# Kernel tuning notes

Measured on AMD Instinct MI355X. Metric: run time of the kernel, lower is better.

The kernel has to match this reference:

```python
"""Hybrid bidirectional encoder trunk: DEPTH layers, each with Hymba-style parallel head groups.

Each layer: a sandwich-normed token-mixing sub-layer followed by a sandwich-normed channel-mixing sub-layer.
  token mixer = one combined input projection whose columns are partitioned into
    group A: bidirectional gated DeltaNet (8 heads x 128, centred width-3 depthwise conv + SiLU on q/k/v,
             L2-normed q/k, per-head decay g = -exp(A_log) * softplus(a + dt_bias), write strength beta = sigmoid(b),
             one chunked scan per direction with separate decay/beta parameters, directions summed,
             per-head gated RMSNorm with an output gate silu(z))
    group B: short gated convolution (8 channel groups x 128): y = B * conv3(C * x), centred width-3 depthwise conv,
             per-group RMSNorm
  group outputs concatenated -> one output projection.
  channel mixer = SwiGLU MLP with a centred width-3 depthwise conv on the gate branch before the activation.
Inputs : x_prompt (BATCH, SEQ, D_MODEL), x_sample (DEC_BATCH, DEC_SEQ, D_MODEL), per-layer weights stacked on a leading DEPTH axis.
Outputs: (y_prompt (BATCH, SEQ, D_MODEL), y_sample (DEC_BATCH, DEC_SEQ, D_MODEL)).
"""
import jax, jax.numpy as jnp
from jax import lax
import numpy as np

D_MODEL = 2048
BATCH = 2
SEQ = 8192
DEPTH = 4
DEC_BATCH = 2
DEC_SEQ = 16384

MIX_DIM = D_MODEL
DN_HEADS = 8
DN_HEAD_DIM = 128
DN_DIM = DN_HEADS * DN_HEAD_DIM
SC_GROUPS = 8
SC_DIM = MIX_DIM - DN_DIM
SC_GROUP_DIM = SC_DIM // SC_GROUPS
CONV_WIDTH = 3
CHUNK = 64
D_FF = 5632
N_GATE_COLS = 4 * DN_HEADS
IN_COLS = 3 * DN_DIM + DN_DIM + N_GATE_COLS + 3 * SC_DIM
NORM_EPS = 1e-6
L2_EPS = 1e-6


def rms_norm(x, w):
    xf = x.astype(jnp.float32)
    y = xf * lax.rsqrt(jnp.mean(xf * xf, axis=-1, keepdims=True) + NORM_EPS)
    return (y * w.astype(jnp.float32)).astype(x.dtype)


def l2_norm(x):
    return x * lax.rsqrt(jnp.sum(x * x, axis=-1, keepdims=True) + L2_EPS)


def dwconv_centred(x, w):
    K = w.shape[0]
    p = K // 2
    T = x.shape[1]
    xp = jnp.pad(x, ((0, 0), (p, p), (0, 0)))
    return sum(xp[:, i:i + T] * w[i] for i in range(K))


def gated_delta_chunked(q, k, v, g, beta):
    """Chunked gated delta rule, one direction (left to right).
    q, k: (N, T, H, Dk) L2-normed; v: (N, T, H, Dv); g (log decay <= 0), beta: (N, T, H). float32.
    S_t = exp(g_t) S_{t-1} (I - beta_t k_t k_t^T) + beta_t k_t v_t^T ;  o_t = S_t^T q_t / sqrt(Dk).
    """
    N, T, H, Dk = q.shape
    Dv = v.shape[-1]
    NC = T // CHUNK

    def to_chunks(t):
        return t.reshape(N, NC, CHUNK, H, -1).transpose(1, 0, 3, 2, 4)

    q = to_chunks(q) * (Dk ** -0.5)
    k = to_chunks(k)
    v = to_chunks(v)
    g = g.reshape(N, NC, CHUNK, H).transpose(1, 0, 3, 2)
    beta = beta.reshape(N, NC, CHUNK, H).transpose(1, 0, 3, 2)
    g = jnp.cumsum(g, axis=-1)

    tri = jnp.tril(jnp.ones((CHUNK, CHUNK), dtype=bool))
    strict = jnp.tril(jnp.ones((CHUNK, CHUNK), dtype=bool), -1)
    eye = jnp.eye(CHUNK, dtype=q.dtype)
    diff = g[..., :, None] - g[..., None, :]
    decay = jnp.where(tri, jnp.exp(jnp.where(tri, diff, 0.0)), 0.0)

    kb = k * beta[..., None]
    vb = v * beta[..., None]
    a_kk = jnp.where(strict, jnp.einsum('znhcd,znhed->znhce', kb, k) * decay, 0.0)
    lower = a_kk + eye
    u = lax.linalg.triangular_solve(lower, vb, left_side=True, lower=True, unit_diagonal=True)
    w = lax.linalg.triangular_solve(lower, kb * jnp.exp(g)[..., None], left_side=True, lower=True, unit_diagonal=True)

    a_qk = jnp.einsum('znhcd,znhed->znhce', q, k) * decay
    qg = q * jnp.exp(g)[..., None]
    kdec = k * jnp.exp(g[..., -1:] - g)[..., None]
    glast = jnp.exp(g[..., -1])

    def step(S, xs):
        qg_i, kdec_i, u_i, w_i, a_i, gl_i = xs
        v_new = u_i - jnp.einsum('nhcd,nhde->nhce', w_i, S)
        o_i = jnp.einsum('nhcd,nhde->nhce', qg_i, S) + jnp.einsum('nhce,nhed->nhcd', a_i, v_new)
        S = S * gl_i[..., None, None] + jnp.einsum('nhcd,nhce->nhde', kdec_i, v_new)
        return S, o_i

    S0 = jnp.zeros((N, H, Dk, Dv), dtype=q.dtype)
    _, o = lax.scan(step, S0, (qg, kdec, u, w, a_qk, glast))
    return o.transpose(1, 0, 3, 2, 4).reshape(N, T, H, Dv)


def token_mixer(h, w_in, conv_qkv, a_log, dt_bias, dn_norm, conv_sc, sc_norm, w_out):
    B, T, _ = h.shape
    p = h @ w_in
    qkv, z, gl, sc = jnp.split(p, [3 * DN_DIM, 4 * DN_DIM, 4 * DN_DIM + N_GATE_COLS], axis=-1)

    qkv = jax.nn.silu(dwconv_centred(qkv, conv_qkv)).astype(jnp.float32)
    q, k, v = jnp.split(qkv, 3, axis=-1)
    q = l2_norm(q.reshape(B, T, DN_HEADS, DN_HEAD_DIM))
    k = l2_norm(k.reshape(B, T, DN_HEADS, DN_HEAD_DIM))
    v = v.reshape(B, T, DN_HEADS, DN_HEAD_DIM)
    gl = gl.astype(jnp.float32).reshape(B, T, 4, DN_HEADS)
    a_gate = gl[:, :, 0:2]
    b_gate = gl[:, :, 2:4]
    g = -jnp.exp(a_log.astype(jnp.float32)) * jax.nn.softplus(a_gate + dt_bias.astype(jnp.float32))
    beta = jax.nn.sigmoid(b_gate)
    flip = lambda t: jnp.flip(t, axis=1)
    q2 = jnp.concatenate([q, flip(q)], axis=0)
    k2 = jnp.concatenate([k, flip(k)], axis=0)
    v2 = jnp.concatenate([v, flip(v)], axis=0)
    g2 = jnp.concatenate([g[:, :, 0], flip(g[:, :, 1])], axis=0)
    beta2 = jnp.concatenate([beta[:, :, 0], flip(beta[:, :, 1])], axis=0)
    o2 = gated_delta_chunked(q2, k2, v2, g2, beta2)
    o = o2[:B] + flip(o2[B:])
    o = rms_norm(o, dn_norm) * jax.nn.silu(z.astype(jnp.float32).reshape(B, T, DN_HEADS, DN_HEAD_DIM))
    o_dn = o.reshape(B, T, DN_DIM).astype(h.dtype)

    b_g, c_g, x_sc = jnp.split(sc, 3, axis=-1)
    y = b_g * dwconv_centred(c_g * x_sc, conv_sc)
    y = rms_norm(y.reshape(B, T, SC_GROUPS, SC_GROUP_DIM), jnp.ones((SC_GROUP_DIM,), dtype=y.dtype))
    y_sc = y.reshape(B, T, SC_DIM) * sc_norm

    return jnp.concatenate([o_dn, y_sc], axis=-1) @ w_out


def conv_glu_ffn(h, w_up, conv_ffn, w_down):
    a, b = jnp.split(h @ w_up, 2, axis=-1)
    a = dwconv_centred(a, conv_ffn)
    return (jax.nn.silu(a) * b) @ w_down


def encoder_layer(x, norm_mix_pre, w_in, conv_qkv, a_log, dt_bias, dn_norm, conv_sc, sc_norm, w_out,
                  norm_mix_post, norm_ffn_pre, w_up, conv_ffn, w_down, norm_ffn_post):
    h = rms_norm(x, norm_mix_pre)
    x = x + rms_norm(token_mixer(h, w_in, conv_qkv, a_log, dt_bias, dn_norm, conv_sc, sc_norm, w_out), norm_mix_post)
    h = rms_norm(x, norm_ffn_pre)
    x = x + rms_norm(conv_glu_ffn(h, w_up, conv_ffn, w_down), norm_ffn_post)
    return x


def setup_inputs(seed: int = 0) -> dict:
    key = jax.random.key(seed)
    ks = jax.random.split(key, 20)
    f32 = jnp.float32
    nrm = lambda k, shape, s: jax.random.normal(k, shape, f32) * s
    gain = lambda k, shape: 1.0 + 0.05 * jax.random.normal(k, shape, f32)
    L = DEPTH
    dt = jnp.exp(jax.random.uniform(ks[5], (L, 2, DN_HEADS), f32, np.log(1e-3), np.log(1e-1)))
    return {
        'x_prompt': jax.random.normal(ks[0], (BATCH, SEQ, D_MODEL), f32),
        'x_sample': jax.random.normal(ks[1], (DEC_BATCH, DEC_SEQ, D_MODEL), f32),
        'norm_mix_pre': gain(ks[2], (L, D_MODEL)),
        'w_in': nrm(ks[3], (L, D_MODEL, IN_COLS), D_MODEL ** -0.5),
        'conv_qkv': nrm(ks[4], (L, CONV_WIDTH, 3 * DN_DIM), CONV_WIDTH ** -0.5),
        'a_log': jnp.log(jax.random.uniform(ks[6], (L, 2, DN_HEADS), f32, 1.0, 16.0)),
        'dt_bias': dt + jnp.log(-jnp.expm1(-dt)),
        'dn_norm': gain(ks[7], (L, DN_HEAD_DIM)),
        'conv_sc': nrm(ks[8], (L, CONV_WIDTH, SC_DIM), CONV_WIDTH ** -0.5),
        'sc_norm': gain(ks[9], (L, SC_DIM)),
        'w_out': nrm(ks[10], (L, MIX_DIM, D_MODEL), MIX_DIM ** -0.5),
        'norm_mix_post': gain(ks[11], (L, D_MODEL)),
        'norm_ffn_pre': gain(ks[12], (L, D_MODEL)),
        'w_up': nrm(ks[13], (L, D_MODEL, 2 * D_FF), D_MODEL ** -0.5),
        'conv_ffn': nrm(ks[14], (L, CONV_WIDTH, D_FF), CONV_WIDTH ** -0.5),
        'w_down': nrm(ks[15], (L, D_FF, D_MODEL), D_FF ** -0.5),
        'norm_ffn_post': gain(ks[16], (L, D_MODEL)),
    }


def reference(x_prompt, x_sample, norm_mix_pre, w_in, conv_qkv, a_log, dt_bias, dn_norm, conv_sc, sc_norm,
              w_out, norm_mix_post, norm_ffn_pre, w_up, conv_ffn, w_down, norm_ffn_post):
    y_prompt = x_prompt
    y_sample = x_sample
    for l in range(DEPTH):
        layer_params = (norm_mix_pre[l], w_in[l], conv_qkv[l], a_log[l], dt_bias[l], dn_norm[l], conv_sc[l],
                        sc_norm[l], w_out[l], norm_mix_post[l], norm_ffn_pre[l], w_up[l], conv_ffn[l], w_down[l],
                        norm_ffn_post[l])
        y_prompt = encoder_layer(y_prompt, *layer_params)
        y_sample = encoder_layer(y_sample, *layer_params)
    return (y_prompt, y_sample)
```

## Files before the change

kernel.hip:

```cpp
#include <hip/hip_runtime.h>
#include <cstdio>
#include <cstdint>
namespace pg8 {
#define PG8_LAS __attribute__((address_space(3)))
typedef unsigned short bf16_t;
typedef short bf16x8 __attribute__((ext_vector_type(8)));
typedef float f32x4 __attribute__((ext_vector_type(4)));
typedef unsigned u32x4 __attribute__((ext_vector_type(4)));
constexpr int BM = 256, BK = 64, HALF = 128, HTB = HALF * BK * 2  , STAGE_BYTES = 8 * HTB, NXCD = 8, WGM = 2;

__host__ __device__ __forceinline__ int lds_byte(int r, int c) { const int st = (r >> 4) * 2 + (c >> 5), rr = r & 15, cc = c & 31, ob = rr * 64 + cc * 2; return st * 1024 + (ob ^ (((ob >> 9) & 1) << 5)); }
__host__ __device__ __forceinline__ void stage_rc(int b, int& R, int& C) { const int st = b / 1024, sb = b % 1024, swz = sb ^ (((sb >> 9) & 1) << 5); R = (st >> 1) * 16 + swz / 64; C = (st & 1) * 32 + (swz % 64) / 2; }
__host__ __device__ __forceinline__ int perm32(int rho) { const int n = rho >> 4, i = rho & 15; return 8 * (i >> 2) + 4 * n + (i & 3); }

struct Unit { int pm, pn; };
struct Gemm { const bf16_t* A; const bf16_t* Bt; int M, N, K; };

struct StaticOrder {
    int nM, nN, nwg, G, c;
    __host__ __device__ void init(int M, int N, int G_, int c_) { nM = M / BM; nN = N / BM; nwg = nM * nN; G = G_; c = c_; }
    __host__ __device__ bool next(int i, Unit& u) const {
        const long L = (long)i * G + c; if (L >= nwg) return false;
        int wgid = (int)L; { const int q = nwg / NXCD, r = nwg % NXCD, xcd = wgid % NXCD, off = wgid / NXCD; wgid = (xcd < r ? xcd * (q + 1) : r * (q + 1) + (xcd - r) * q) + off; }
        const int nig = WGM * nN, gid = wgid / nig, fm = gid * WGM, gsz = (nM - fm) < WGM ? (nM - fm) : WGM;
        u.pm = fm + ((wgid % nig) % gsz); u.pn = (wgid % nig) / gsz; return true;
    }
    __device__ __forceinline__ void a_ready(const Unit&) const {}
    __device__ __forceinline__ void done(const Unit&) const {}
};
__device__ __forceinline__ unsigned cvt_pk_bf16(float lo, float hi) { unsigned r; asm volatile("v_cvt_pk_bf16_f32 %0, %1, %2" : "=v"(r) : "v"(lo), "v"(hi)); return r; }
typedef float f32x2 __attribute__((ext_vector_type(2)));
struct RangeOrder : StaticOrder {
    int L0, L1, Gs, cs;
    __device__ bool next(int i, Unit& u) const {
        const long L = (long)L0 + (long)i * Gs + cs; if (cs < 0 || L >= L1) return false;
        int wgid = (int)L; { const int q = nwg / NXCD, r = nwg % NXCD, xcd = wgid % NXCD, off = wgid / NXCD; wgid = (xcd < r ? xcd * (q + 1) : r * (q + 1) + (xcd - r) * q) + off; }
        const int nig = WGM * nN, gid = wgid / nig, fm = gid * WGM, gsz = (nM - fm) < WGM ? (nM - fm) : WGM;
        u.pm = fm + ((wgid % nig) % gsz); u.pn = (wgid % nig) / gsz; return true;
    }
};
struct EpiBf16R {
    static constexpr bool PERM = true, AFTER_DRAIN = false, BH32 = true;
    bf16_t* O0; int ld0; int npn0; bf16_t* O1; int ld1;
    __device__ __forceinline__ void operator()(const f32x4 (&acc)[2][2][4][2], const Unit& u, int wr, int wc, int fr, int fq) const {
        const int lane = 16 * fq + fr, sr = lane >> 3, sp = lane & 7;
        const int src = (16 * (sp & 3) + sr + 8 * (sp >> 2)) << 2;
        const int row0 = u.pm * BM + wr * 64 + sr;
        bf16_t* base; int ldc, colt;
        if (u.pn < npn0) { base = O0; ldc = ld0; colt = u.pn * BM; } else { base = O1; ldc = ld1; colt = (u.pn - npn0) * BM; }
        const int col0 = colt + wc * 64 + 8 * sp;
#pragma unroll
        for (int ai = 0; ai < 2; ++ai)
#pragma unroll
            for (int m = 0; m < 4; ++m) { bf16_t* rowp = base + (size_t)(row0 + ai * HALF + m * 16) * ldc + col0;
                unsigned w0[4], w1[4];
#pragma unroll
                for (int bj = 0; bj < 2; ++bj) { const f32x4 v0 = acc[ai][bj][m][0], v1 = acc[ai][bj][m][1]; unsigned* w = bj ? w1 : w0;
                    w[0] = cvt_pk_bf16(v0[0], v0[1]); w[1] = cvt_pk_bf16(v0[2], v0[3]); w[2] = cvt_pk_bf16(v1[0], v1[1]); w[3] = cvt_pk_bf16(v1[2], v1[3]); }
                u32x4 a, b;
#pragma unroll
                for (int q = 0; q < 4; ++q) {
                    const int ea = __builtin_amdgcn_update_dpp((int)w0[q], (int)w1[q], 0x118, 0xf, 0xf, false);
                    const int eb = __builtin_amdgcn_update_dpp((int)w0[q], (int)w1[q], 0x108, 0xf, 0xf, false);
                    a[q] = (unsigned)__builtin_amdgcn_ds_bpermute(src, ea);
                    b[q] = (unsigned)__builtin_amdgcn_ds_bpermute(src ^ (8 << 2), eb); }
                *(u32x4*)(rowp) = a; *(u32x4*)(rowp + (size_t)8 * ldc) = b; }
    }
};
struct EpiGlu {
    static constexpr bool PERM = true, AFTER_DRAIN = false, BH32 = false;
    bf16_t* HM; const float* cw; float* SA; float* SB; PG8_LAS float* XL; int dff;
    __device__ __forceinline__ void operator()(const f32x4 (&acc)[2][2][4][2], const Unit& u, int wr, int wc, int fr, int fq) const {
        const int chl = 32 * wc + 8 * fq, ch0 = 128 * u.pn + chl;
        f32x4 w0[2], w1[2], w2[2];
#pragma unroll
        for (int n = 0; n < 2; ++n) { w0[n] = *(const f32x4*)(cw + ch0 + 4 * n); w1[n] = *(const f32x4*)(cw + dff + ch0 + 4 * n); w2[n] = *(const f32x4*)(cw + 2 * dff + ch0 + 4 * n); }
#pragma unroll
        for (int ai = 0; ai < 2; ++ai) { const int bi = 2 * ai + wr;
            if (fr == 0) {
#pragma unroll
                for (int n = 0; n < 2; ++n) *(PG8_LAS f32x4*)(XL + bi * 128 + chl + 4 * n) = acc[ai][0][0][n]; }
            if (fr == 15) {
#pragma unroll
                for (int n = 0; n < 2; ++n) *(PG8_LAS f32x4*)(XL + 512 + bi * 128 + chl + 4 * n) = acc[ai][0][3][n]; }
        }
        if (wr == 0 && fr < 2) {
#pragma unroll
            for (int n = 0; n < 2; ++n) { *(f32x4*)(SA + ((size_t)u.pm * 4 + fr) * dff + ch0 + 4 * n) = acc[0][0][0][n]; if (fr == 0) *(f32x4*)(SB + ((size_t)u.pm * 2) * dff + ch0 + 4 * n) = acc[0][1][0][n]; } }
        if (wr == 1 && fr >= 14) {
#pragma unroll
            for (int n = 0; n < 2; ++n) { *(f32x4*)(SA + ((size_t)u.pm * 4 + fr - 12) * dff + ch0 + 4 * n) = acc[1][0][3][n]; if (fr == 15) *(f32x4*)(SB + ((size_t)u.pm * 2 + 1) * dff + ch0 + 4 * n) = acc[1][1][3][n]; } }
        asm volatile("s_waitcnt lgkmcnt(0)\n\ts_barrier" ::: "memory");
        f32x4 w0m[2], w2m[2];
#pragma unroll
        for (int n = 0; n < 2; ++n)
#pragma unroll
            for (int j = 0; j < 4; ++j) { w0m[n][j] = fr == 0 ? w0[n][j] : 0.f; w2m[n][j] = fr == 15 ? w2[n][j] : 0.f; }
#pragma unroll
        for (int ai = 0; ai < 2; ++ai) { const int bi = 2 * ai + wr;
            unsigned ow[4][4];
#pragma unroll
            for (int n = 0; n < 2; ++n) {
                const f32x4 pblk = bi > 0 ? *(const PG8_LAS f32x4*)(XL + 512 + (bi - 1) * 128 + chl + 4 * n) : (f32x4){0.f, 0.f, 0.f, 0.f};
                const f32x4 nblk = bi < 3 ? *(const PG8_LAS f32x4*)(XL + (bi + 1) * 128 + chl + 4 * n) : (f32x4){0.f, 0.f, 0.f, 0.f};
#pragma unroll
                for (int m = 0; m < 4; ++m) { float o[4]; f32x2 sv[2];
#pragma unroll
                    for (int jp = 0; jp < 4; jp += 2) {
                        const float c0 = acc[ai][0][m][n][jp], c1 = acc[ai][0][m][n][jp + 1];
                        const float p0 = m > 0 ? acc[ai][0][m > 0 ? m - 1 : 0][n][jp] : pblk[jp], p1 = m > 0 ? acc[ai][0][m > 0 ? m - 1 : 0][n][jp + 1] : pblk[jp + 1];
                        const float n0 = m < 3 ? acc[ai][0][m < 3 ? m + 1 : 3][n][jp] : nblk[jp], n1 = m < 3 ? acc[ai][0][m < 3 ? m + 1 : 3][n][jp + 1] : nblk[jp + 1];
                        float s0, s1;
                        asm("v_mul_f32 %0, %8, %2\n\tv_mul_f32 %1, %9, %3\n\t"
                            "v_fmac_f32_dpp %0, %2, %10 row_shr:1 row_mask:0xf bank_mask:0xf bound_ctrl:1\n\t"
                            "v_fmac_f32_dpp %1, %3, %11 row_shr:1 row_mask:0xf bank_mask:0xf bound_ctrl:1\n\t"
                            "v_fmac_f32_dpp %0, %2, %12 row_shl:1 row_mask:0xf bank_mask:0xf bound_ctrl:1\n\t"
                            "v_fmac_f32_dpp %1, %3, %13 row_shl:1 row_mask:0xf bank_mask:0xf bound_ctrl:1\n\t"
                            "v_fmac_f32_dpp %0, %4, %14 row_ror:1 row_mask:0xf bank_mask:0xf bound_ctrl:1\n\t"
                            "v_fmac_f32_dpp %1, %5, %15 row_ror:1 row_mask:0xf bank_mask:0xf bound_ctrl:1\n\t"
                            "v_fmac_f32_dpp %0, %6, %16 row_ror:15 row_mask:0xf bank_mask:0xf bound_ctrl:1\n\t"
                            "v_fmac_f32_dpp %1, %7, %17 row_ror:15 row_mask:0xf bank_mask:0xf bound_ctrl:1"
                            : "=&v"(s0), "=&v"(s1)
                            : "v"(c0), "v"(c1), "v"(p0), "v"(p1), "v"(n0), "v"(n1), "v"(w1[n][jp]), "v"(w1[n][jp + 1]), "v"(w0[n][jp]), "v"(w0[n][jp + 1]),
                              "v"(w2[n][jp]), "v"(w2[n][jp + 1]), "v"(w0m[n][jp]), "v"(w0m[n][jp + 1]), "v"(w2m[n][jp]), "v"(w2m[n][jp + 1]));
                        sv[jp >> 1] = (f32x2){s0, s1}; }
                    const f32x2 ta = sv[0] * -1.4426950408889634f, tb = sv[1] * -1.4426950408889634f;
                    const f32x2 da = (f32x2){__builtin_amdgcn_exp2f(ta.x), __builtin_amdgcn_exp2f(ta.y)} + 1.f, db = (f32x2){__builtin_amdgcn_exp2f(tb.x), __builtin_amdgcn_exp2f(tb.y)} + 1.f;
                    const f32x2 va = {acc[ai][1][m][n][0], acc[ai][1][m][n][1]}, vb = {acc[ai][1][m][n][2], acc[ai][1][m][n][3]};
                    const f32x2 pa = sv[0] * va, pb2 = sv[1] * vb;
                    const f32x2 oa = pa * (f32x2){__builtin_amdgcn_rcpf(da.x), __builtin_amdgcn_rcpf(da.y)}, ob = pb2 * (f32x2){__builtin_amdgcn_rcpf(db.x), __builtin_amdgcn_rcpf(db.y)};
                    o[0] = oa.x; o[1] = oa.y; o[2] = ob.x; o[3] = ob.y;
                    ow[m][2 * n] = cvt_pk_bf16(o[0], o[1]); ow[m][2 * n + 1] = cvt_pk_bf16(o[2], o[3]); }
            }
#pragma unroll
            for (int m = 0; m < 4; ++m) { u32x4 w; w.x = ow[m][0]; w.y = ow[m][1]; w.z = ow[m][2]; w.w = ow[m][3];
                *(u32x4*)(HM + (size_t)(u.pm * BM + 128 * ai + 64 * wr + 16 * m + fr) * dff + ch0) = w; }
        }
    }
};
template <class Epi, class Sched, bool ALIGN_EPI = false, bool SP2 = false>
__device__ __forceinline__ void gemm_phase(PG8_LAS unsigned char* lds, const Gemm g, const Sched& S, const Epi& E) {
    int tid_o = threadIdx.x; asm volatile("" : "+v"(tid_o)); const int tid = tid_o, wid = __builtin_amdgcn_readfirstlane(tid >> 6), lane = tid & 63, wr = wid >> 2, wc = wid & 3, fr = lane & 15, fq = lane >> 4;
    const int K = g.K, nt = K / BK;
    unsigned voffA[2], voffB[2];
#pragma unroll
    for (int i = 0; i < 2; ++i) { int R, C; stage_rc(tid * 16 + i * 8192, R, C); const int Rb = Epi::BH32 ? ((R >> 5) * 64 + perm32(R & 31)) : Epi::PERM ? ((R & ~31) + perm32(R & 31)) : R;
        voffA[i] = (unsigned)(R * K + C) * 2u; voffB[i] = (unsigned)(Rb * K + C) * 2u; }
    const size_t kstep = (size_t)(BK * 2);
    const size_t hstep = (size_t)HALF * K * 2;
    const size_t tstep = 2 * hstep;
    const size_t hstepB = Epi::BH32 ? (size_t)32 * K * 2 : hstep;
    const unsigned ldsw = (unsigned)wid * 1024u;
    const int aoff = lds_byte(wr * 64 + fr, fq * 8), boff = lds_byte(wc * 32 + fr, fq * 8);
#define PG8_SA(b, h) (((b) * 2 + (h)) * HTB)
#define PG8_SB(b, h) ((4 + (b) * 2 + (h)) * HTB)
#define PG8_STAGE(bufoff, gbase, voff) do { _Pragma("unroll") for (int _i = 0; _i < 2; ++_i) \
        __builtin_amdgcn_global_load_lds((const unsigned*)((const char*)(gbase) + (voff)[_i]), (PG8_LAS unsigned*)(lds + (bufoff) + ldsw + _i * 8192), 16, 0, 0); } while (0)
#define PG8_LDA(dst, b, h) do { _Pragma("unroll") for (int m = 0; m < 4; ++m) _Pragma("unroll") for (int k = 0; k < 2; ++k) dst[m][k] = *(const PG8_LAS bf16x8*)(lds + PG8_SA(b, h) + aoff + m * 2048 + k * 1024); } while (0)
#define PG8_LDB(dst, b, h) do { _Pragma("unroll") for (int n = 0; n < 2; ++n) _Pragma("unroll") for (int k = 0; k < 2; ++k) dst[n][k] = *(const PG8_LAS bf16x8*)(lds + PG8_SB(b, h) + boff + n * 2048 + k * 1024); } while (0)
#define PG8_MMA(ai, bj, At, Bt) do { __builtin_amdgcn_s_setprio(1); _Pragma("unroll") for (int m = 0; m < 4; ++m) _Pragma("unroll") for (int n = 0; n < 2; ++n) _Pragma("unroll") for (int k = 0; k < 2; ++k) \
        acc[ai][bj][m][n] = __builtin_amdgcn_mfma_f32_16x16x32_bf16(Bt[n][k], At[m][k], acc[ai][bj][m][n], 0, 0, 0); __builtin_amdgcn_s_setprio(0); } while (0)
#define PG8_WAIT_V(n) asm volatile("s_waitcnt vmcnt(" #n ")" ::: "memory")
#define PG8_WAIT_L(n) asm volatile("s_waitcnt lgkmcnt(" #n ")" ::: "memory")
#define PG8_BAR __builtin_amdgcn_s_barrier()
#define PG8_SCHED __builtin_amdgcn_sched_barrier(0)
    Unit cur, nxt; int ui = 0;
    if (!S.next(0, cur)) return;
    f32x4 acc[2][2][4][2];
#pragma unroll
    for (int a = 0; a < 2; ++a)
#pragma unroll
        for (int b = 0; b < 2; ++b)
#pragma unroll
            for (int m = 0; m < 4; ++m)
#pragma unroll
                for (int n = 0; n < 2; ++n) acc[a][b][m][n] = (f32x4){0.f, 0.f, 0.f, 0.f};
    bf16x8 At[4][2], B0[2][2], B1[2][2];
    const char* cA = (const char*)g.A + (size_t)cur.pm * tstep; const char* cB = (const char*)g.Bt + (size_t)cur.pn * tstep;
    S.a_ready(cur);
    if constexpr (SP2) {
        PG8_STAGE(PG8_SB(0, 0), cB, voffB); PG8_STAGE(PG8_SB(0, 1), cB + hstepB, voffB); PG8_STAGE(PG8_SA(0, 0), cA, voffA); PG8_STAGE(PG8_SA(0, 1), cA + hstep, voffA);
        if (wr == 1) PG8_BAR;
        PG8_WAIT_V(2); PG8_BAR;
        PG8_STAGE(PG8_SB(1, 0), cB + kstep, voffB); PG8_STAGE(PG8_SA(1, 0), cA + kstep, voffA); PG8_STAGE(PG8_SB(1, 1), cB + hstepB + kstep, voffB);
        PG8_WAIT_V(6); PG8_BAR;
    } else {
        PG8_STAGE(PG8_SB(0, 0), cB, voffB); PG8_STAGE(PG8_SA(0, 0), cA, voffA); PG8_STAGE(PG8_SB(0, 1), cB + hstepB, voffB); PG8_STAGE(PG8_SA(0, 1), cA + hstep, voffA);
        if (wr == 1) PG8_BAR;
        PG8_WAIT_V(4); PG8_BAR;
        PG8_STAGE(PG8_SB(1, 0), cB + kstep, voffB); PG8_STAGE(PG8_SA(1, 0), cA + kstep, voffA); PG8_STAGE(PG8_SB(1, 1), cB + hstepB + kstep, voffB);
        PG8_WAIT_V(6); PG8_BAR;
    }
    for (;;) {
        const bool has_next = S.next(ui + 1, nxt);
        const char* nA = has_next ? (const char*)g.A + (size_t)nxt.pm * tstep : cA; const char* nB = has_next ? (const char*)g.Bt + (size_t)nxt.pn * tstep : cB;
        for (int t = 0; t < nt; t += 2) {
            const bool last = (t == nt - 2);
            const char* a1 = cA + (size_t)(t + 1) * kstep;
            const char* a2 = last ? nA : cA + (size_t)(t + 2) * kstep; const char* b2 = last ? nB : cB + (size_t)(t + 2) * kstep;
            const char* a3 = a2 + kstep; const char* b3 = b2 + kstep;
            if (last && has_next) S.a_ready(nxt);
            if constexpr (SP2) {
            PG8_LDB(B0, 0, 0); PG8_LDB(B1, 0, 1); PG8_SCHED; PG8_LDA(At, 0, 0); PG8_STAGE(PG8_SA(1, 1), a1 + hstep, voffA);
            PG8_WAIT_V(8); PG8_WAIT_L(0); PG8_BAR; PG8_MMA(0, 0, At, B0); PG8_MMA(0, 1, At, B1); PG8_BAR; PG8_SCHED;
            PG8_LDA(At, 0, 1); PG8_STAGE(PG8_SB(0, 0), b2, voffB); PG8_STAGE(PG8_SB(0, 1), b2 + hstepB, voffB); PG8_STAGE(PG8_SA(0, 0), a2, voffA);
            PG8_WAIT_V(8); PG8_WAIT_L(0); PG8_BAR; PG8_MMA(1, 0, At, B0); PG8_MMA(1, 1, At, B1); PG8_BAR; PG8_SCHED;
            PG8_LDB(B0, 1, 0); PG8_LDB(B1, 1, 1); PG8_SCHED; PG8_LDA(At, 1, 0); PG8_STAGE(PG8_SA(0, 1), a2 + hstep, voffA);
            PG8_WAIT_V(8); PG8_WAIT_L(0); PG8_BAR; PG8_MMA(0, 0, At, B0); PG8_MMA(0, 1, At, B1); PG8_BAR; PG8_SCHED;
            PG8_LDA(At, 1, 1); PG8_STAGE(PG8_SB(1, 0), b3, voffB); PG8_STAGE(PG8_SB(1, 1), b3 + hstepB, voffB); PG8_STAGE(PG8_SA(1, 0), a3, voffA);
            PG8_WAIT_V(8); PG8_WAIT_L(0); PG8_BAR; PG8_MMA(1, 0, At, B0); PG8_MMA(1, 1, At, B1); PG8_BAR; PG8_SCHED;
            } else {
            PG8_LDB(B0, 0, 0); PG8_SCHED; PG8_LDA(At, 0, 0); PG8_STAGE(PG8_SA(1, 1), a1 + hstep, voffA);
            PG8_WAIT_L(8); PG8_BAR; PG8_WAIT_L(0); PG8_MMA(0, 0, At, B0); PG8_BAR; PG8_SCHED;
            PG8_LDB(B1, 0, 1); PG8_STAGE(PG8_SB(0, 0), b2, voffB);
            PG8_BAR; PG8_WAIT_L(0); PG8_MMA(0, 1, At, B1); PG8_BAR;
            PG8_LDA(At, 0, 1); PG8_STAGE(PG8_SA(0, 0), a2, voffA);
            PG8_BAR; PG8_WAIT_L(0); PG8_MMA(1, 0, At, B0); PG8_BAR; PG8_SCHED;
            PG8_STAGE(PG8_SB(0, 1), b2 + hstepB, voffB);
            PG8_WAIT_V(6); PG8_BAR; PG8_MMA(1, 1, At, B1); PG8_BAR;
            PG8_LDB(B0, 1, 0); PG8_SCHED; PG8_LDA(At, 1, 0); PG8_STAGE(PG8_SA(0, 1), a2 + hstep, voffA);
            PG8_WAIT_L(8); PG8_BAR; PG8_WAIT_L(0); PG8_MMA(0, 0, At, B0); PG8_BAR; PG8_SCHED;
            PG8_LDB(B1, 1, 1); PG8_STAGE(PG8_SB(1, 0), b3, voffB);
            PG8_BAR; PG8_WAIT_L(0); PG8_MMA(0, 1, At, B1); PG8_BAR;
            PG8_LDA(At, 1, 1); PG8_STAGE(PG8_SA(1, 0), a3, voffA);
            PG8_BAR; PG8_WAIT_L(0); PG8_MMA(1, 0, At, B0); PG8_BAR; PG8_SCHED;
            PG8_STAGE(PG8_SB(1, 1), b3 + hstepB, voffB);
            PG8_WAIT_V(6); PG8_BAR; PG8_MMA(1, 1, At, B1); PG8_BAR;
            }
        }
        if constexpr (ALIGN_EPI) { if (wr == 0) PG8_BAR; }
        if constexpr (!Epi::AFTER_DRAIN) { E(acc, cur, wr, wc, fr, fq); S.done(cur); }
        if (!has_next) break;
#pragma unroll
        for (int a = 0; a < 2; ++a)
#pragma unroll
            for (int b = 0; b < 2; ++b)
#pragma unroll
                for (int m = 0; m < 4; ++m)
#pragma unroll
                    for (int n = 0; n < 2; ++n) acc[a][b][m][n] = (f32x4){0.f, 0.f, 0.f, 0.f};
        cur = nxt; cA = nA; cB = nB; ++ui;
        if constexpr (ALIGN_EPI) { if (wr == 1) PG8_BAR; }
    }
    PG8_WAIT_V(0);
    if constexpr (!ALIGN_EPI) { if (wr == 0) PG8_BAR; }
    PG8_BAR;
    if constexpr (Epi::AFTER_DRAIN) { E.fused(acc, cur, wr, wc, fr, fq, lds, wid, lane); S.done(cur); }
#undef PG8_SA
#undef PG8_SB
#undef PG8_STAGE
#undef PG8_LDA
#undef PG8_LDB
#undef PG8_MMA
#undef PG8_WAIT_V
#undef PG8_WAIT_L
#undef PG8_BAR
#undef PG8_SCHED
}
}
#ifndef PG8_SP2
#define PG8_SP2 true
#endif
#ifndef PG8_ALIGN
#define PG8_ALIGN true
#endif

constexpr int NWAVES = 8;
constexpr int DM = 2048, DEPTH = 4, TP = 16384, TSM = 32768, TT = TP + TSM;
constexpr int NQKV = 3072, NDNR = 4128, NDN = 4352, NSC = 3072, NIN = NDN + NSC, INCOLS = 7200;
constexpr int DFF = 5632, NUP = 2 * DFF;
constexpr int NHEAD = 8, HD = 128, CH = 64;
constexpr int SECROWS = 16384, NSEC = 3;
constexpr float NORM_EPS = 1e-6f, L2_EPS = 1e-6f;

constexpr size_t MiB = 1u << 20;
constexpr size_t WS_CTL = 0, CTL_ZERO_BYTES = 1 * MiB;
constexpr size_t WS_WIN = 1 * MiB, WS_WOUT = 30 * MiB, WS_WUP = 38 * MiB, WS_WDN = 82 * MiB;
constexpr size_t OFF_H = 0, OFF_QN = 0, OFF_KN = 2048, OFF_MIX = 4096, OFF_PDN = 8192, OFF_M = 8192, OFF_HMID = 4096, OFF_PSC = 16896, OFF_W0 = 16896, OFF_W1 = 18944, OFF_UT0 = 20992, OFF_F = 16896;
constexpr size_t OFF_UT1 = 23040, OFF_SA = 23040, OFF_SB = 23392, OFF_AQ0 = 25088, OFF_AQ1 = 26112, OFF_GC0 = 27136, OFF_GC1 = 27232, ROW_BYTES = 27328;
constexpr size_t WS_ARENA_P = 105 * MiB, WS_ARENA_S = WS_ARENA_P + ROW_BYTES * TP, WS_END = WS_ARENA_S + ROW_BYTES * TSM;
static_assert(WS_WIN + (size_t)NIN * DM * 2 <= WS_WOUT && WS_WOUT + (size_t)DM * DM * 2 <= WS_WUP && WS_WUP + (size_t)NUP * DM * 2 <= WS_WDN && WS_WDN + (size_t)DM * DFF * 2 <= WS_ARENA_P, "weights map");
static_assert(WS_END <= 1408 * MiB && OFF_HMID + 11264 <= OFF_F && OFF_SB + 176 <= OFF_AQ0 && OFF_M + 4096 <= OFF_PSC, "arena map");
constexpr int CW_BAR = 4096;

constexpr int RING_OFF = 0, RING_BYTES = 147456;
constexpr int EXTRA_OFF = RING_BYTES, LDSCTL_OFF = RING_BYTES + 8192, MISC_OFF = LDSCTL_OFF + 320;
constexpr int LDS_BYTES = RING_BYTES + 8192 + 512;

#define GAS __attribute__((address_space(1)))
#define LAS __attribute__((address_space(3)))
typedef unsigned short bf16;
typedef unsigned v4u __attribute__((ext_vector_type(4)));
typedef unsigned v2u __attribute__((ext_vector_type(2)));
typedef float f32x4 __attribute__((ext_vector_type(4)));
typedef GAS unsigned gu32;
#define RLX_AGENT __ATOMIC_RELAXED, __HIP_MEMORY_SCOPE_AGENT
#define LDS_WAIT() asm volatile("s_waitcnt lgkmcnt(0)" ::: "memory")
#define VM_WAIT() asm volatile("s_waitcnt vmcnt(0)" ::: "memory")
#define LDS_BAR() asm volatile("s_waitcnt lgkmcnt(0)\n\ts_barrier" ::: "memory")
typedef __bf16 bf2_t __attribute__((ext_vector_type(2)));
typedef float f2_t __attribute__((ext_vector_type(2)));
__device__ __forceinline__ unsigned cvt2(float a, float b) { const f2_t v = {a, b}; return __builtin_bit_cast(unsigned, __builtin_convertvector(v, bf2_t)); }
__device__ __forceinline__ unsigned f2bf(float f) { unsigned u = __builtin_bit_cast(unsigned, f); return (u + 0x7fffu + ((u >> 16) & 1u)) >> 16; }
__device__ __forceinline__ unsigned pk2(float lo, float hi) { return cvt2(lo, hi); }
__device__ __forceinline__ float bflo(unsigned u) { return __builtin_bit_cast(float, u << 16); }
__device__ __forceinline__ float bfhi(unsigned u) { return __builtin_bit_cast(float, u & 0xffff0000u); }
__device__ __forceinline__ float bf1(bf16 b) { return __builtin_bit_cast(float, ((unsigned)b) << 16); }
__device__ __forceinline__ void unpack8(const v4u w, float (&f)[8]) { f[0] = bflo(w.x); f[1] = bfhi(w.x); f[2] = bflo(w.y); f[3] = bfhi(w.y); f[4] = bflo(w.z); f[5] = bfhi(w.z); f[6] = bflo(w.w); f[7] = bfhi(w.w); }
__device__ __forceinline__ float wave_sum(float v) {
// ... 703 lines not shown
}
template <int MODE>
__device__ __forceinline__ void normres_phase(const Str st, size_t src_off, const float* gpost, float* out, const float* gnext, int blk, int G) {
    PHASE_IDX();
    const bf16* src = SPTR(st, bf16, src_off); bf16* H = SPTR(st, bf16, OFF_H); float* xout = out + (size_t)st.row0 * DM;
    f32x4 gp[8], gx[8];
#pragma unroll
    for (int j = 0; j < 8; ++j) { const int e = 8 * lane + 512 * (j >> 1) + 4 * (j & 1); gp[j] = *(const GAS f32x4*)(gpost + e); gx[j] = MODE != 2 ? *(const GAS f32x4*)(gnext + e) : (f32x4){0.f, 0.f, 0.f, 0.f}; }
    for (int m = gw; m < st.R; m += NGW) {
        float* slot = xout + (size_t)m * DM;
        if constexpr (MODE == 1) norm_res_row<true, false>(src + (size_t)m * DM, gp, st.xin + (size_t)m * DM, slot, MODE != 2, gx, H + (size_t)m * DM, lane);
        else if constexpr (MODE == 2) norm_res_row<false, true>(src + (size_t)m * DM, gp, slot, slot, MODE != 2, gx, H + (size_t)m * DM, lane);
        else norm_res_row<false, false>(src + (size_t)m * DM, gp, slot, slot, MODE != 2, gx, H + (size_t)m * DM, lane);
    }
}
__global__ void __launch_bounds__(NWAVES * 64, 2) enc_fwd(Args args) {
    extern __shared__ __attribute__((aligned(16))) unsigned char lds_raw[];
    LAS unsigned char* lds = (LAS unsigned char*)lds_raw;
    volatile LAS unsigned* MISC = (volatile LAS unsigned*)(lds + MISC_OFF);
    const int G = gridDim.x, blk = blockIdx.x;
    unsigned char* ws = args.ws;
    gu32* ctl = (gu32*)(ws + WS_CTL);
    for (int u = threadIdx.x; u < (LDS_BYTES - LDSCTL_OFF) / 4; u += NWAVES * 64) ((LAS unsigned*)(lds + LDSCTL_OFF))[u] = 0u;
    __syncthreads();
    XcdBarrier bar = xcd_barrier_post((unsigned*)(ctl + CW_BAR), MISC + 8);
#define GRID_BAR() xcd_barrier(bar)
#define WSP(T, off) ((T*)(ws + (off)))
    const Str SP{0, TP, ws + WS_ARENA_P, args.in[0]}, SS{TP, TSM, ws + WS_ARENA_S, args.in[1]};

#define PHASE_IN_R(st, L0_, L1_, Gs_, cs_)    do { pg8::Gemm g{SPTR(st, bf16, OFF_H), WSP(bf16, WS_WIN), (st).R, NIN, DM}; pg8::RangeOrder S; S.init((st).R, NIN, G, blk); S.L0 = (L0_); S.L1 = (L1_); S.Gs = (Gs_); S.cs = (cs_); \
          pg8::EpiBf16R E{SPTR(st, bf16, OFF_PDN), NDN, NDN / 256, SPTR(st, bf16, OFF_PSC), NSC}; \
          pg8::gemm_phase<pg8::EpiBf16R, pg8::RangeOrder, PG8_ALIGN, PG8_SP2>(lds + RING_OFF, g, S, E); } while (0)
#define PHASE_IN(st)    PHASE_IN_R(st, 0, ((st).R / 256) * (NIN / 256), G, blk)
#define PHASE_OUT(st)   do { pg8::Gemm g{SPTR(st, bf16, OFF_MIX), WSP(bf16, WS_WOUT), (st).R, DM, DM}; pg8::StaticOrder S; S.init((st).R, DM, G, blk); \
          pg8::EpiBf16R E{SPTR(st, bf16, OFF_M), DM, 1 << 20, SPTR(st, bf16, OFF_M), DM}; \
          pg8::gemm_phase<pg8::EpiBf16R, pg8::StaticOrder, PG8_ALIGN, PG8_SP2>(lds + RING_OFF, g, S, E); } while (0)
#define PHASE_UP(st, l, L0_, L1_, Gs_, cs_)   do { pg8::Gemm g{SPTR(st, bf16, OFF_H), WSP(bf16, WS_WUP), (st).R, NUP, DM}; pg8::RangeOrder S; S.init((st).R, NUP, G, blk); S.L0 = (L0_); S.L1 = (L1_); S.Gs = (Gs_); S.cs = (cs_); \
          pg8::EpiGlu E{SPTR(st, bf16, OFF_HMID), args.in[14] + (size_t)(l) * 3 * DFF, SPTR(st, float, OFF_SA), SPTR(st, float, OFF_SB), (LAS float*)(lds + EXTRA_OFF), DFF}; \
          pg8::gemm_phase<pg8::EpiGlu, pg8::RangeOrder, true, PG8_SP2>(lds + RING_OFF, g, S, E); } while (0)
#define PHASE_DOWN(st, L0_, L1_, Gs_, cs_)    do { pg8::Gemm g{SPTR(st, bf16, OFF_HMID), WSP(bf16, WS_WDN), (st).R, DM, DFF}; pg8::RangeOrder S; S.init((st).R, DM, G, blk); S.L0 = (L0_); S.L1 = (L1_); S.Gs = (Gs_); S.cs = (cs_); \
          pg8::EpiBf16R E{SPTR(st, bf16, OFF_F), DM, 1 << 20, SPTR(st, bf16, OFF_F), DM}; \
          pg8::gemm_phase<pg8::EpiBf16R, pg8::RangeOrder, PG8_ALIGN, PG8_SP2>(lds + RING_OFF, g, S, E); } while (0)
#define PHASE_SC(st, l)    sc_phase(st, args.in[8] + (size_t)(l) * 3 * 1024, args.in[9] + (size_t)(l) * 1024, blk, G)
#define PHASE_PREP(st, l)  delta_prep(st, args.in[4] + (size_t)(l) * 3 * NQKV, args.in[5] + (l) * 16, args.in[6] + (l) * 16, lds, blk, G)
#define PHASE_COMB(st, l)  combine_fast(st, args.in[7] + (l) * 128, lds, blk, G)
#define PHASE_NB(st, l)    do { if ((l) == 0) normres_phase<1>(st, OFF_M, args.in[11] + (size_t)(l) * DM, args.out, args.in[12] + (size_t)(l) * DM, blk, G); \
                                else normres_phase<0>(st, OFF_M, args.in[11] + (size_t)(l) * DM, args.out, args.in[12] + (size_t)(l) * DM, blk, G); } while (0)
#define PHASE_NC(st, l)    do { if ((l) + 1 < DEPTH) normres_phase<0>(st, OFF_F, args.in[16] + (size_t)(l) * DM, args.out, args.in[2] + (size_t)((l) + 1) * DM, blk, G); \
                                else normres_phase<2>(st, OFF_F, args.in[16] + (size_t)(l) * DM, args.out, nullptr, blk, G); } while (0)
#define PHASE_FIX(st, l)   glu_fixup_phase(st, args.in[14] + (size_t)(l) * 3 * DFF, blk, G)
#define CONVERT(l, which)  convert_weights(args.in[3] + (size_t)(l) * DM * INCOLS, args.in[10] + (size_t)(l) * DM * DM, args.in[13] + (size_t)(l) * DM * NUP, args.in[15] + (size_t)(l) * DFF * DM, which, ws, lds, blk, G)
    constexpr int UP_P = (TP / 256) * (NUP / 256), UP_P_HEAD = 192 * 14;
    constexpr int IN_S = (TSM / 256) * (NIN / 256), IN_S_HEAD = 192 * 17;
    constexpr int DN_S = (TSM / 256) * (DM / 256), DN_S_HEAD = 192 * 5;
    static_assert(DN_S - DN_S_HEAD == 64 && IN_S - IN_S_HEAD == 64 * 7, "unit split");

    CONVERT(0, 3);
    norm0_phase(SP, args.in[2], blk, G); norm0_phase(SS, args.in[2], blk, G);
    GRID_BAR();
    PHASE_IN(SP); GRID_BAR();
    PHASE_SC(SP, 0); GRID_BAR();
    PHASE_PREP(SP, 0); GRID_BAR();
    if (blk < 64) { delta_scan(SP, lds, blk, G); sub_barrier(bar, 64u); combine_fast(SP, args.in[7], lds, blk, 64); __syncthreads(); PHASE_IN_R(SS, IN_S_HEAD, IN_S, 64, blk); }
    else          { PHASE_IN_R(SS, 0, IN_S_HEAD, 192, blk - 64); }
    GRID_BAR();
    PHASE_OUT(SP); GRID_BAR();

    for (int l = 0; l < DEPTH; ++l) {
        PHASE_NB(SP, l); PHASE_SC(SS, l);
        GRID_BAR();
        PHASE_PREP(SS, l);
        GRID_BAR();
        if (blk < 64) { delta_scan(SS, lds, blk, G); PHASE_UP(SP, l, UP_P_HEAD, UP_P, 64, blk); }
        else          { PHASE_UP(SP, l, 0, UP_P_HEAD, 192, blk - 64); }
        GRID_BAR();
        PHASE_COMB(SS, l); PHASE_FIX(SP, l);
        GRID_BAR();
        PHASE_OUT(SS); PHASE_DOWN(SP, 0, (TP / 256) * (DM / 256), G, blk);
        GRID_BAR();
        PHASE_NB(SS, l); PHASE_NC(SP, l);
        if (l + 1 < DEPTH) CONVERT(l + 1, 1);
        GRID_BAR();
        if (l + 1 < DEPTH) {
            PHASE_IN(SP); PHASE_UP(SS, l, 0, (TSM / 256) * (NUP / 256), G, blk);
            GRID_BAR();
            PHASE_SC(SP, l + 1); PHASE_FIX(SS, l);
            GRID_BAR();
            PHASE_PREP(SP, l + 1);
            GRID_BAR();
            if (blk < 64) { delta_scan(SP, lds, blk, G); sub_barrier(bar, 64u * (unsigned)(l + 2)); combine_fast(SP, args.in[7] + (l + 1) * 128, lds, blk, 64); __syncthreads();
                            PHASE_DOWN(SS, DN_S_HEAD, DN_S, 64, blk); }
            else          { PHASE_DOWN(SS, 0, DN_S_HEAD, 192, blk - 64); }
            GRID_BAR();
            PHASE_NC(SS, l);
            CONVERT(l + 1, 2);
            GRID_BAR();
            PHASE_OUT(SP); PHASE_IN(SS);
            GRID_BAR();
        } else {
            PHASE_UP(SS, l, 0, (TSM / 256) * (NUP / 256), G, blk);
            GRID_BAR();
            PHASE_FIX(SS, l);
            GRID_BAR();
            PHASE_DOWN(SS, 0, DN_S, G, blk);
            GRID_BAR();
            PHASE_NC(SS, l);
        }
    }
    if (__hip_atomic_load((gu32*)(ctl + CW_BAR + XB_TMO), RLX_AGENT) != 0u) {
        const float q = __builtin_nanf(""); int tz = threadIdx.x; asm volatile("" : "+v"(tz));
        for (size_t i = (size_t)blk * (NWAVES * 64) + tz; i < (size_t)TT * DM; i += (size_t)G * NWAVES * 64) args.out[i] = q;
    }
}

extern "C" void kernel_launch(void* const* d_in, const int* in_sizes, int n_in, void* d_out, int out_size, void* d_ws, size_t ws_size, hipStream_t stream) {
    static int grid = 0;
    if (grid == 0) {
        if (n_in != 17 || out_size != TT * DM || ws_size < WS_END) { fprintf(stderr, "kernel_launch: unexpected shapes (n_in %d out %d ws %zu)\n", n_in, out_size, ws_size); grid = -1; return; }
        int dev = 0, cus = 0, per_cu = 0;
        if (hipGetDevice(&dev) != hipSuccess || hipDeviceGetAttribute(&cus, hipDeviceAttributeMultiprocessorCount, dev) != hipSuccess) { grid = -1; return; }
        if (hipFuncSetAttribute((const void*)enc_fwd, hipFuncAttributeMaxDynamicSharedMemorySize, LDS_BYTES) != hipSuccess) { fprintf(stderr, "kernel_launch: hipFuncSetAttribute failed\n"); grid = -1; return; }
        if (hipOccupancyMaxActiveBlocksPerMultiprocessor(&per_cu, (const void*)enc_fwd, NWAVES * 64, LDS_BYTES) != hipSuccess || per_cu < 1) { fprintf(stderr, "kernel_launch: occupancy query says %d\n", per_cu); grid = -1; (void)hipGetLastError(); return; }
        grid = cus;
    }
    if (grid < 0) return;
    if (hipMemsetAsync((char*)d_ws + WS_CTL, 0, CTL_ZERO_BYTES, stream) != hipSuccess) return;
    Args a{};
    for (int i = 0; i < 17; ++i) a.in[i] = (const float*)d_in[i];
    a.out = (float*)d_out; a.ws = (unsigned char*)d_ws;
    hipLaunchKernelGGL(enc_fwd, dim3(grid), dim3(NWAVES * 64), LDS_BYTES, stream, a);
}
```

Measured before the change: 21.36 ms.

## Drop BH32 B-row layout in bf16 epilogue and split IN phase tail across blocks

```diff
diff --git a/kernel.hip b/kernel.hip
--- a/kernel.hip
+++ b/kernel.hip
@@ -40,35 +40,29 @@
     }
 };
 struct EpiBf16R {
-    static constexpr bool PERM = true, AFTER_DRAIN = false, BH32 = true;
+    static constexpr bool PERM = true, AFTER_DRAIN = false;
     bf16_t* O0; int ld0; int npn0; bf16_t* O1; int ld1;
     __device__ __forceinline__ void operator()(const f32x4 (&acc)[2][2][4][2], const Unit& u, int wr, int wc, int fr, int fq) const {
-        const int lane = 16 * fq + fr, sr = lane >> 3, sp = lane & 7;
-        const int src = (16 * (sp & 3) + sr + 8 * (sp >> 2)) << 2;
+        const int lane = 16 * fq + fr, sr = lane >> 2, sq = lane & 3;
+        const int src = (16 * sq + sr) << 2;
         const int row0 = u.pm * BM + wr * 64 + sr;
         bf16_t* base; int ldc, colt;
         if (u.pn < npn0) { base = O0; ldc = ld0; colt = u.pn * BM; } else { base = O1; ldc = ld1; colt = (u.pn - npn0) * BM; }
-        const int col0 = colt + wc * 64 + 8 * sp;
+        const int col0 = colt + wc * 32 + 8 * sq;
 #pragma unroll
         for (int ai = 0; ai < 2; ++ai)
 #pragma unroll
             for (int m = 0; m < 4; ++m) { bf16_t* rowp = base + (size_t)(row0 + ai * HALF + m * 16) * ldc + col0;
-                unsigned w0[4], w1[4];
-#pragma unroll
-                for (int bj = 0; bj < 2; ++bj) { const f32x4 v0 = acc[ai][bj][m][0], v1 = acc[ai][bj][m][1]; unsigned* w = bj ? w1 : w0;
-                    w[0] = cvt_pk_bf16(v0[0], v0[1]); w[1] = cvt_pk_bf16(v0[2], v0[3]); w[2] = cvt_pk_bf16(v1[0], v1[1]); w[3] = cvt_pk_bf16(v1[2], v1[3]); }
-                u32x4 a, b;
-#pragma unroll
-                for (int q = 0; q < 4; ++q) {
-                    const int ea = __builtin_amdgcn_update_dpp((int)w0[q], (int)w1[q], 0x118, 0xf, 0xf, false);
-                    const int eb = __builtin_amdgcn_update_dpp((int)w0[q], (int)w1[q], 0x108, 0xf, 0xf, false);
-                    a[q] = (unsigned)__builtin_amdgcn_ds_bpermute(src, ea);
-                    b[q] = (unsigned)__builtin_amdgcn_ds_bpermute(src ^ (8 << 2), eb); }
-                *(u32x4*)(rowp) = a; *(u32x4*)(rowp + (size_t)8 * ldc) = b; }
+#pragma unroll
+                for (int bj = 0; bj < 2; ++bj) { const f32x4 v0 = acc[ai][bj][m][0], v1 = acc[ai][bj][m][1];
+                    u32x4 w; w.x = cvt_pk_bf16(v0[0], v0[1]); w.y = cvt_pk_bf16(v0[2], v0[3]); w.z = cvt_pk_bf16(v1[0], v1[1]); w.w = cvt_pk_bf16(v1[2], v1[3]);
+                    u32x4 t; t.x = (unsigned)__builtin_amdgcn_ds_bpermute(src, (int)w.x); t.y = (unsigned)__builtin_amdgcn_ds_bpermute(src, (int)w.y);
+                    t.z = (unsigned)__builtin_amdgcn_ds_bpermute(src, (int)w.z); t.w = (unsigned)__builtin_amdgcn_ds_bpermute(src, (int)w.w);
+                    *(u32x4*)(rowp + bj * HALF) = t; } }
     }
 };
 struct EpiGlu {
-    static constexpr bool PERM = true, AFTER_DRAIN = false, BH32 = false;
+    static constexpr bool PERM = true, AFTER_DRAIN = false;
     bf16_t* HM; const float* cw; float* SA; float* SB; PG8_LAS float* XL; int dff;
     __device__ __forceinline__ void operator()(const f32x4 (&acc)[2][2][4][2], const Unit& u, int wr, int wc, int fr, int fq) const {
         const int chl = 32 * wc + 8 * fq, ch0 = 128 * u.pn + chl;
@@ -144,12 +138,11 @@
     const int K = g.K, nt = K / BK;
     unsigned voffA[2], voffB[2];
 #pragma unroll
-    for (int i = 0; i < 2; ++i) { int R, C; stage_rc(tid * 16 + i * 8192, R, C); const int Rb = Epi::BH32 ? ((R >> 5) * 64 + perm32(R & 31)) : Epi::PERM ? ((R & ~31) + perm32(R & 31)) : R;
+    for (int i = 0; i < 2; ++i) { int R, C; stage_rc(tid * 16 + i * 8192, R, C); const int Rb = Epi::PERM ? ((R & ~31) + perm32(R & 31)) : R;
         voffA[i] = (unsigned)(R * K + C) * 2u; voffB[i] = (unsigned)(Rb * K + C) * 2u; }
     const size_t kstep = (size_t)(BK * 2);
     const size_t hstep = (size_t)HALF * K * 2;
     const size_t tstep = 2 * hstep;
-    const size_t hstepB = Epi::BH32 ? (size_t)32 * K * 2 : hstep;
     const unsigned ldsw = (unsigned)wid * 1024u;
     const int aoff = lds_byte(wr * 64 + fr, fq * 8), boff = lds_byte(wc * 32 + fr, fq * 8);
 #define PG8_SA(b, h) (((b) * 2 + (h)) * HTB)
@@ -179,16 +172,16 @@
     const char* cA = (const char*)g.A + (size_t)cur.pm * tstep; const char* cB = (const char*)g.Bt + (size_t)cur.pn * tstep;
     S.a_ready(cur);
     if constexpr (SP2) {
-        PG8_STAGE(PG8_SB(0, 0), cB, voffB); PG8_STAGE(PG8_SB(0, 1), cB + hstepB, voffB); PG8_STAGE(PG8_SA(0, 0), cA, voffA); PG8_STAGE(PG8_SA(0, 1), cA + hstep, voffA);
+        PG8_STAGE(PG8_SB(0, 0), cB, voffB); PG8_STAGE(PG8_SB(0, 1), cB + hstep, voffB); PG8_STAGE(PG8_SA(0, 0), cA, voffA); PG8_STAGE(PG8_SA(0, 1), cA + hstep, voffA);
         if (wr == 1) PG8_BAR;
         PG8_WAIT_V(2); PG8_BAR;
-        PG8_STAGE(PG8_SB(1, 0), cB + kstep, voffB); PG8_STAGE(PG8_SA(1, 0), cA + kstep, voffA); PG8_STAGE(PG8_SB(1, 1), cB + hstepB + kstep, voffB);
+        PG8_STAGE(PG8_SB(1, 0), cB + kstep, voffB); PG8_STAGE(PG8_SA(1, 0), cA + kstep, voffA); PG8_STAGE(PG8_SB(1, 1), cB + hstep + kstep, voffB);
         PG8_WAIT_V(6); PG8_BAR;
     } else {
-        PG8_STAGE(PG8_SB(0, 0), cB, voffB); PG8_STAGE(PG8_SA(0, 0), cA, voffA); PG8_STAGE(PG8_SB(0, 1), cB + hstepB, voffB); PG8_STAGE(PG8_SA(0, 1), cA + hstep, voffA);
+        PG8_STAGE(PG8_SB(0, 0), cB, voffB); PG8_STAGE(PG8_SA(0, 0), cA, voffA); PG8_STAGE(PG8_SB(0, 1), cB + hstep, voffB); PG8_STAGE(PG8_SA(0, 1), cA + hstep, voffA);
         if (wr == 1) PG8_BAR;
         PG8_WAIT_V(4); PG8_BAR;
-        PG8_STAGE(PG8_SB(1, 0), cB + kstep, voffB); PG8_STAGE(PG8_SA(1, 0), cA + kstep, voffA); PG8_STAGE(PG8_SB(1, 1), cB + hstepB + kstep, voffB);
+        PG8_STAGE(PG8_SB(1, 0), cB + kstep, voffB); PG8_STAGE(PG8_SA(1, 0), cA + kstep, voffA); PG8_STAGE(PG8_SB(1, 1), cB + hstep + kstep, voffB);
         PG8_WAIT_V(6); PG8_BAR;
     }
     for (;;) {
@@ -203,11 +196,11 @@
             if constexpr (SP2) {
             PG8_LDB(B0, 0, 0); PG8_LDB(B1, 0, 1); PG8_SCHED; PG8_LDA(At, 0, 0); PG8_STAGE(PG8_SA(1, 1), a1 + hstep, voffA);
             PG8_WAIT_V(8); PG8_WAIT_L(0); PG8_BAR; PG8_MMA(0, 0, At, B0); PG8_MMA(0, 1, At, B1); PG8_BAR; PG8_SCHED;
-            PG8_LDA(At, 0, 1); PG8_STAGE(PG8_SB(0, 0), b2, voffB); PG8_STAGE(PG8_SB(0, 1), b2 + hstepB, voffB); PG8_STAGE(PG8_SA(0, 0), a2, voffA);
+            PG8_LDA(At, 0, 1); PG8_STAGE(PG8_SB(0, 0), b2, voffB); PG8_STAGE(PG8_SB(0, 1), b2 + hstep, voffB); PG8_STAGE(PG8_SA(0, 0), a2, voffA);
             PG8_WAIT_V(8); PG8_WAIT_L(0); PG8_BAR; PG8_MMA(1, 0, At, B0); PG8_MMA(1, 1, At, B1); PG8_BAR; PG8_SCHED;
             PG8_LDB(B0, 1, 0); PG8_LDB(B1, 1, 1); PG8_SCHED; PG8_LDA(At, 1, 0); PG8_STAGE(PG8_SA(0, 1), a2 + hstep, voffA);
             PG8_WAIT_V(8); PG8_WAIT_L(0); PG8_BAR; PG8_MMA(0, 0, At, B0); PG8_MMA(0, 1, At, B1); PG8_BAR; PG8_SCHED;
-            PG8_LDA(At, 1, 1); PG8_STAGE(PG8_SB(1, 0), b3, voffB); PG8_STAGE(PG8_SB(1, 1), b3 + hstepB, voffB); PG8_STAGE(PG8_SA(1, 0), a3, voffA);
+            PG8_LDA(At, 1, 1); PG8_STAGE(PG8_SB(1, 0), b3, voffB); PG8_STAGE(PG8_SB(1, 1), b3 + hstep, voffB); PG8_STAGE(PG8_SA(1, 0), a3, voffA);
             PG8_WAIT_V(8); PG8_WAIT_L(0); PG8_BAR; PG8_MMA(1, 0, At, B0); PG8_MMA(1, 1, At, B1); PG8_BAR; PG8_SCHED;
             } else {
             PG8_LDB(B0, 0, 0); PG8_SCHED; PG8_LDA(At, 0, 0); PG8_STAGE(PG8_SA(1, 1), a1 + hstep, voffA);
@@ -216,7 +209,7 @@
             PG8_BAR; PG8_WAIT_L(0); PG8_MMA(0, 1, At, B1); PG8_BAR;
             PG8_LDA(At, 0, 1); PG8_STAGE(PG8_SA(0, 0), a2, voffA);
             PG8_BAR; PG8_WAIT_L(0); PG8_MMA(1, 0, At, B0); PG8_BAR; PG8_SCHED;
-            PG8_STAGE(PG8_SB(0, 1), b2 + hstepB, voffB);
+            PG8_STAGE(PG8_SB(0, 1), b2 + hstep, voffB);
             PG8_WAIT_V(6); PG8_BAR; PG8_MMA(1, 1, At, B1); PG8_BAR;
             PG8_LDB(B0, 1, 0); PG8_SCHED; PG8_LDA(At, 1, 0); PG8_STAGE(PG8_SA(0, 1), a2 + hstep, voffA);
             PG8_WAIT_L(8); PG8_BAR; PG8_WAIT_L(0); PG8_MMA(0, 0, At, B0); PG8_BAR; PG8_SCHED;
@@ -224,7 +217,7 @@
             PG8_BAR; PG8_WAIT_L(0); PG8_MMA(0, 1, At, B1); PG8_BAR;
             PG8_LDA(At, 1, 1); PG8_STAGE(PG8_SA(1, 0), a3, voffA);
             PG8_BAR; PG8_WAIT_L(0); PG8_MMA(1, 0, At, B0); PG8_BAR; PG8_SCHED;
-            PG8_STAGE(PG8_SB(1, 1), b3 + hstepB, voffB);
+            PG8_STAGE(PG8_SB(1, 1), b3 + hstep, voffB);
             PG8_WAIT_V(6); PG8_BAR; PG8_MMA(1, 1, At, B1); PG8_BAR;
             }
         }
@@ -1094,7 +1087,8 @@
         if (l + 1 < DEPTH) CONVERT(l + 1, 1);
         GRID_BAR();
         if (l + 1 < DEPTH) {
-            PHASE_IN(SP); PHASE_UP(SS, l, 0, (TSM / 256) * (NUP / 256), G, blk);
+            PHASE_IN_R(SP, 0, 7 * 256, G, blk); PHASE_IN_R(SP, 7 * 256, (TP / 256) * (NIN / 256), 64, ((blk & 7) < 2) ? ((blk >> 3) * 2 + (blk & 7)) : -1);
+            PHASE_UP(SS, l, 0, (TSM / 256) * (NUP / 256), G, blk);
             GRID_BAR();
             PHASE_SC(SP, l + 1); PHASE_FIX(SS, l);
             GRID_BAR();
```

After: 21.34 ms. No clear change (-0.1%).
